# Performance work log

Hardware: AMD Instinct MI355X
Metric: run time of the kernel (lower is better)

## Reference

```python
import functools
import jax, jax.numpy as jnp
from jax import lax

D_MODEL = 1024
BATCH = 32
SEQ = 256
DEPTH = 1
DEC_BATCH = 8
DEC_SEQ = 1024
PAST_LEN = 256

GRID_W = 64
N_HEADS = 8
N_KV_HEADS = 2
HEAD_DIM = 64
GROUP = N_HEADS // N_KV_HEADS
ATTN_W = N_HEADS * HEAD_DIM
KV_W = N_KV_HEADS * HEAD_DIM
WINDOW = 128
ATTN_SCALE = HEAD_DIM ** -0.5
ROPE_BASE = 10000.0
ROPE_PAIRS_AXIS = HEAD_DIM // 4
D_RNN = 512
N_RNN_BLOCKS = 8
RNN_BLOCK = D_RNN // N_RNN_BLOCKS
CONV_W = 4
CONV_LEFT = 2
RG_C = 8.0
D_MIX = ATTN_W + D_RNN
D_IN = ATTN_W + 2 * KV_W + 2 * D_RNN
N_MOD = 6
PEER_HEADS = 8
N_KEYS = 128
N_EXPERTS = N_KEYS * N_KEYS
PEER_DQ = 256
PEER_TOPK = 16
PEER_BLOCK = 128
EPS = 1e-6


def rms_norm(x, g):
    xf = x.astype(jnp.float32)
    y = xf * lax.rsqrt(jnp.mean(xf * xf, axis=-1, keepdims=True) + EPS)
    return (y * g.astype(jnp.float32)).astype(x.dtype)


def modulated_norm(x, g, shift, scale):
    return rms_norm(x, g) * (1 + scale) + shift


def adaln_mods(cvec, w_mod, b_mod):
    m = jnp.einsum('...d,de->...e', jax.nn.silu(cvec), w_mod) + b_mod
    return jnp.split(m, N_MOD, axis=-1)


def centred_dwconv(x, conv_w, conv_b):
    S = x.shape[1]
    xp = jnp.pad(x, ((0, 0), (CONV_LEFT, CONV_W - 1 - CONV_LEFT), (0, 0)))
    y = conv_b
    for j in range(CONV_W):
        y = y + xp[:, j:j + S] * conv_w[j]
    return y


def mixer_inputs(h, w_in, conv_w, conv_b):
    B, S = h.shape[:2]
    p = jnp.einsum('bsd,dp->bsp', h, w_in)
    q, k, v, xr, yg = jnp.split(p, [ATTN_W, ATTN_W + KV_W, ATTN_W + 2 * KV_W, ATTN_W + 2 * KV_W + D_RNN], axis=-1)
    q = q.reshape(B, S, N_HEADS, HEAD_DIM)
    k = k.reshape(B, S, N_KV_HEADS, HEAD_DIM)
    v = v.reshape(B, S, N_KV_HEADS, HEAD_DIM)
    xr = centred_dwconv(xr, conv_w, conv_b)
    return q, k, v, xr, yg


def block_diag(x, w):
    xb = x.reshape(x.shape[:-1] + (N_RNN_BLOCKS, RNN_BLOCK))
    return jnp.einsum('bsnc,ncd->bsnd', xb, w).reshape(x.shape)


def _lin_combine(left, right):
    a1, b1 = left
    a2, b2 = right
    return (a1 * a2, a2 * b1 + b2)


def rglru_direction(xr, w_a, b_a, w_i, b_i, lam, h0, reverse):
    xf = xr.astype(jnp.float32)
    r = jax.nn.sigmoid(block_diag(xf, w_a) + b_a)
    gi = jax.nn.sigmoid(block_diag(xf, w_i) + b_i)
    log_a = -RG_C * r * jax.nn.softplus(-lam.astype(jnp.float32))
    a = jnp.exp(log_a)
    b = jnp.sqrt(-jnp.expm1(2.0 * log_a)) * gi * xf
    a_cum, b_cum = lax.associative_scan(_lin_combine, (a, b), reverse=reverse, axis=1)
    return a_cum * h0[:, None, :].astype(jnp.float32) + b_cum


def rglru_mixer(xr, yg, rg_w_a, rg_b_a, rg_w_i, rg_b_i, rg_lambda, h0_f, h0_b):
    hf = rglru_direction(xr, rg_w_a[0], rg_b_a[0], rg_w_i[0], rg_b_i[0], rg_lambda[0], h0_f, False)
    hb = rglru_direction(xr, rg_w_a[1], rg_b_a[1], rg_w_i[1], rg_b_i[1], rg_lambda[1], h0_b, True)
    o = ((hf + hb) * jax.nn.gelu(yg.astype(jnp.float32))).astype(xr.dtype)
    return o, hf[:, -1], hb[:, 0]


def axial_rope(rows):
    row = jnp.repeat(jnp.arange(rows, dtype=jnp.float32), GRID_W)
    col = jnp.tile(jnp.arange(GRID_W, dtype=jnp.float32), rows)
    inv = ROPE_BASE ** (-jnp.arange(ROPE_PAIRS_AXIS, dtype=jnp.float32) / ROPE_PAIRS_AXIS)
    ang = jnp.concatenate([row[:, None] * inv, col[:, None] * inv], axis=-1)
    return jnp.cos(ang), jnp.sin(ang)


def apply_rope(x, cos, sin):
    xf = x.astype(jnp.float32)
    c = cos[None, :, None, :]
    s = sin[None, :, None, :]
    x1, x2 = xf[..., :HEAD_DIM // 2], xf[..., HEAD_DIM // 2:]
    return jnp.concatenate([x1 * c - x2 * s, x2 * c + x1 * s], axis=-1).astype(x.dtype)


def context_attention(q, k, v, sink):
    B, S = q.shape[:2]
    qg = q.reshape(B, S, N_KV_HEADS, GROUP, HEAD_DIM)
    s = jnp.einsum('bqkgd,bckd->bkgqc', qg, k).astype(jnp.float32) * ATTN_SCALE
    sk = jnp.broadcast_to(sink.astype(jnp.float32).reshape(1, N_KV_HEADS, GROUP, 1, 1), s.shape[:-1] + (1,))
    p = jax.nn.softmax(jnp.concatenate([s, sk], axis=-1), axis=-1)[..., :-1]
    o = jnp.einsum('bkgqc,bckd->bqkgd', p.astype(v.dtype), v)
    return o.reshape(B, S, ATTN_W)


def band_blocks(t, nb):
    B = t.shape[0]
    tp = jnp.pad(t, ((0, 0), (WINDOW, WINDOW), (0, 0), (0, 0))).reshape(B, nb + 2, WINDOW, N_KV_HEADS, HEAD_DIM)
    return jnp.concatenate([tp[:, :-2], tp[:, 1:-1], tp[:, 2:]], axis=2)


def latent_attention(q, k, v, sink, *, cos, sin, k_ctx, v_ctx):
    B, S = q.shape[:2]
    nb = S // WINDOW
    q = apply_rope(q, cos, sin)
    k = apply_rope(k, cos, sin)
    qb = q.reshape(B, nb, WINDOW, N_KV_HEADS, GROUP, HEAD_DIM)
    k_band = band_blocks(k, nb)
    v_band = band_blocks(v, nb)
    s_band = jnp.einsum('bnqkgd,bnckd->bkgnqc', qb, k_band).astype(jnp.float32) * ATTN_SCALE
    s_ctx = jnp.einsum('bnqkgd,bckd->bkgnqc', qb, k_ctx).astype(jnp.float32) * ATTN_SCALE
    blk = jnp.arange(nb)[:, None, None]
    qpos = blk * WINDOW + jnp.arange(WINDOW)[None, :, None]
    kpos = (blk - 1) * WINDOW + jnp.arange(3 * WINDOW)[None, None, :]
    mask = (jnp.abs(qpos - kpos) <= WINDOW) & (kpos >= 0) & (kpos < S)
    s_band = jnp.where(mask, s_band, -jnp.inf)
    sk = jnp.broadcast_to(sink.astype(jnp.float32).reshape(1, N_KV_HEADS, GROUP, 1, 1, 1), s_ctx.shape[:-1] + (1,))
    p = jax.nn.softmax(jnp.concatenate([s_band, s_ctx, sk], axis=-1), axis=-1)
    n_band = 3 * WINDOW
    n_ctx = k_ctx.shape[1]
    p_band = p[..., :n_band].astype(v.dtype)
    p_ctx = p[..., n_band:n_band + n_ctx].astype(v.dtype)
    o = (jnp.einsum('bkgnqc,bnckd->bnqkgd', p_band, v_band)
         + jnp.einsum('bkgnqc,bckd->bnqkgd', p_ctx, v_ctx))
    return o.reshape(B, S, ATTN_W)


def peer(h, w_query, sub_keys, u_tab, v_tab):
    B, S, D = h.shape
    xt = h.reshape((B * S) // PEER_BLOCK, PEER_BLOCK, D)

    def retrieve(xb):
        q = jnp.einsum('td,dhq->thq', xb, w_query)
        q1, q2 = jnp.split(q, 2, axis=-1)
        s1 = jnp.einsum('thq,hkq->thk', q1, sub_keys[:, 0]).astype(jnp.float32)
        s2 = jnp.einsum('thq,hkq->thk', q2, sub_keys[:, 1]).astype(jnp.float32)
        v1, i1 = lax.top_k(s1, PEER_TOPK)
        v2, i2 = lax.top_k(s2, PEER_TOPK)
        cand = (v1[..., :, None] + v2[..., None, :]).reshape(PEER_BLOCK, PEER_HEADS, PEER_TOPK * PEER_TOPK)
        cid = (i1[..., :, None] * N_KEYS + i2[..., None, :]).reshape(PEER_BLOCK, PEER_HEADS, PEER_TOPK * PEER_TOPK)
        best, pos = lax.top_k(cand, PEER_TOPK)
        eid = jnp.take_along_axis(cid, pos, axis=-1)
        g = jax.nn.softmax(best, axis=-1)
        u = jnp.take(u_tab, eid, axis=0)
        act = jax.nn.gelu(jnp.einsum('td,thkd->thk', xb, u).astype(jnp.float32))
        vv = jnp.take(v_tab, eid, axis=0)
        return jnp.einsum('thk,thkd->td', (g * act).astype(vv.dtype), vv)

    return lax.map(retrieve, xt).reshape(B, S, D)


def trunk_layer(x, mods, lw, attend, h0_f, h0_b):
    (g_mix, g_ffn, w_in, conv_w, conv_b, rg_w_a, rg_b_a, rg_w_i, rg_b_i, rg_lambda,
     attn_sink, w_out, pq, psk, pu, pv) = lw
    sh1, sc1, ga1, sh2, sc2, ga2 = mods
    h = modulated_norm(x, g_mix, sh1, sc1)
    q, k, v, xr, yg = mixer_inputs(h, w_in, conv_w, conv_b)
    o_att = attend(q, k, v, attn_sink)
    o_rnn, hf, hb = rglru_mixer(xr, yg, rg_w_a, rg_b_a, rg_w_i, rg_b_i, rg_lambda, h0_f, h0_b)
    mix = jnp.concatenate([o_att, o_rnn.astype(o_att.dtype)], axis=-1)
    x = x + ga1 * jnp.einsum('bsm,md->bsd', mix, w_out)
    h2 = modulated_norm(x, g_ffn, sh2, sc2)
    x = x + ga2 * peer(h2, pq, psk, pu, pv)
    return x, k, v, hf, hb


def setup_inputs(seed: int = 0) -> dict:
    key = jax.random.key(seed)
    ks = jax.random.split(key, 32)
    f32 = jnp.float32
    nrm = lambda k, shape, s: jax.random.normal(k, shape, f32) * s
    a0 = jax.random.uniform(ks[13], (DEPTH, 2, D_RNN), f32, 0.9, 0.999)
    sig = a0 ** (1.0 / RG_C)
    rg_lambda = jnp.log(sig) - jnp.log1p(-sig)
    return {
        "x_prompt": nrm(ks[0], (BATCH, SEQ, D_MODEL), 1.0),
        "x_sample": nrm(ks[1], (DEC_BATCH, DEC_SEQ, D_MODEL), 1.0),
        "cache_k": nrm(ks[2], (DEC_BATCH, DEPTH, PAST_LEN, N_KV_HEADS, HEAD_DIM), 1.0),
        "cache_v": nrm(ks[3], (DEC_BATCH, DEPTH, PAST_LEN, N_KV_HEADS, HEAD_DIM), 1.0),
        "state_rnn": nrm(ks[4], (DEC_BATCH, DEPTH, 2, D_RNN), 0.5),
        "c": nrm(ks[5], (DEC_BATCH, D_MODEL), 1.0),
        "c_ctx": nrm(ks[6], (D_MODEL,), 1.0),
        "w_mod": nrm(ks[7], (DEPTH, D_MODEL, N_MOD * D_MODEL), 0.5 * D_MODEL ** -0.5),
        "b_mod": nrm(ks[8], (DEPTH, N_MOD * D_MODEL), 0.02),
        "g_norm_mix": 1.0 + nrm(ks[9], (DEPTH, D_MODEL), 0.1),
        "g_norm_ffn": 1.0 + nrm(ks[10], (DEPTH, D_MODEL), 0.1),
        "w_in": nrm(ks[11], (DEPTH, D_MODEL, D_IN), D_MODEL ** -0.5),
        "conv_w": nrm(ks[12], (DEPTH, CONV_W, D_RNN), CONV_W ** -0.5),
        "conv_b": nrm(ks[14], (DEPTH, D_RNN), 0.02),
        "rg_w_a": nrm(ks[15], (DEPTH, 2, N_RNN_BLOCKS, RNN_BLOCK, RNN_BLOCK), RNN_BLOCK ** -0.5),
        "rg_b_a": nrm(ks[16], (DEPTH, 2, D_RNN), 0.02),
        "rg_w_i": nrm(ks[17], (DEPTH, 2, N_RNN_BLOCKS, RNN_BLOCK, RNN_BLOCK), RNN_BLOCK ** -0.5),
        "rg_b_i": nrm(ks[18], (DEPTH, 2, D_RNN), 0.02),
        "rg_lambda": rg_lambda,
        "attn_sink": nrm(ks[19], (DEPTH, N_HEADS), 0.5),
        "w_out": nrm(ks[20], (DEPTH, D_MIX, D_MODEL), D_MIX ** -0.5),
        "peer_w_query": nrm(ks[21], (DEPTH, D_MODEL, PEER_HEADS, PEER_DQ), D_MODEL ** -0.5),
        "peer_sub_keys": nrm(ks[22], (DEPTH, PEER_HEADS, 2, N_KEYS, PEER_DQ // 2), (PEER_DQ // 2) ** -0.5),
        "peer_u": nrm(ks[23], (DEPTH, N_EXPERTS, D_MODEL), D_MODEL ** -0.5),
        "peer_v": nrm(ks[24], (DEPTH, N_EXPERTS, D_MODEL), PEER_HEADS ** -0.5),
        "g_final": 1.0 + nrm(ks[25], (D_MODEL,), 0.1),
    }


def reference(x_prompt, x_sample, cache_k, cache_v, state_rnn, c, c_ctx, w_mod, b_mod,
              g_norm_mix, g_norm_ffn, w_in, conv_w, conv_b, rg_w_a, rg_b_a, rg_w_i, rg_b_i,
              rg_lambda, attn_sink, w_out, peer_w_query, peer_sub_keys, peer_u, peer_v, g_final):
    n_lat = x_sample.shape[1]
# ... rest of the reference not shown
```

## Files before the change

### kernel.hip

```cpp
#include <hip/hip_runtime.h>
#include <cstdio>
#include <cstdint>

#ifndef MK_DUP
#define MK_DUP -1
#endif
#ifndef MK_DRY_SKIP
#define MK_DRY_SKIP 0
#endif
#ifndef MK_N_LAUNCHES
#define MK_N_LAUNCHES 1
#endif

namespace pg8 {
#define PG8_LAS __attribute__((address_space(3)))
typedef unsigned short bf16_t;
typedef short bf16x8 __attribute__((ext_vector_type(8)));
typedef float f32x4 __attribute__((ext_vector_type(4)));
typedef unsigned u32x4 __attribute__((ext_vector_type(4)));
typedef unsigned u32x2 __attribute__((ext_vector_type(2)));
constexpr int BM = 256, BK = 64, HALF = 128, HTB = HALF * BK * 2, STAGE_BYTES = 8 * HTB, NXCD = 8, WGM = 8;

__host__ __device__ __forceinline__ int lds_byte(int r, int c) { const int st = (r >> 4) * 2 + (c >> 5), rr = r & 15, cc = c & 31, ob = rr * 64 + cc * 2; return st * 1024 + (ob ^ (((ob >> 9) & 1) << 5)); }
__host__ __device__ __forceinline__ void stage_rc(int b, int& R, int& C) { const int st = b / 1024, sb = b % 1024, swz = sb ^ (((sb >> 9) & 1) << 5); R = (st >> 1) * 16 + swz / 64; C = (st & 1) * 32 + (swz % 64) / 2; }
// ... 752 lines not shown
    const int S = lat ? SEQ_L : SEQ_C, tokbase = lat ? NCTX + seq * SEQ_L : seq * SEQ_C, nchunk = S / 128;
    unsigned char* hb = F.lds + dirh * RL_HALF;
    float* XC32 = (float*)hb; unsigned char* XCB = hb + RL_XCB;
    f32x2* AGG = (f32x2*)(F.lds + RL_AGG) + dirh * 256; float* CARRY = (float*)(F.lds + RL_CARRY) + dirh * 64; const float* CW = (const float*)(F.lds + RL_CW);
    const unsigned char* WG = F.lds + RL_WG + dirh * 16384;
    const bf16* XR = (const bf16*)(F.ws + WS_XR) + (size_t)tokbase * 512 + n * 64;
    float* HX = (float*)(F.ws + (REV ? WS_H : WS_HF)) + (size_t)tokbase * 512 + n * 64;
    const int t = F.tid & 255, c8 = t & 7, tg = t >> 3;
    float ba[2], bi[2], sp8[2];
#pragma unroll
    for (int chh = 0; chh < 2; ++chh) { const int pe = dirh * 512 + n * 64 + chh * 32 + r32; ba[chh] = -LOG2E * F.in[I_RGBA][pe]; bi[chh] = -LOG2E * F.in[I_RGBI][pe];
        const float nl = -F.in[I_RGLAM][pe]; sp8[chh] = -8.f * LOG2E * (nl > 20.f ? nl : log1pf(__expf(nl))); }
    v4u xin[7];
#define RL_XLOAD(c0_) do { _Pragma("unroll") for (int i = 0; i < 7; ++i) { const int pos = (c0_) + 4 * tg - 2 + i; \
        xin[i] = (pos >= 0 && pos < S) ? *(const v4u*)(XR + (size_t)pos * 512 + 8 * c8) : (v4u){0u, 0u, 0u, 0u}; } } while (0)
    RL_XLOAD((REV ? nchunk - 1 : 0) * 128);
    float newcarry[2] = {0.f, 0.f};
    const bool last_tile = REV ? (w4 == 0) : (w4 == 3);
#pragma unroll 1
    for (int k = 0; k < nchunk; ++k) {
        const int c0 = (REV ? nchunk - 1 - k : k) * 128;
        {
            const f32x4 b0 = *(const f32x4*)(CW + 256 + 8 * c8), b1 = *(const f32x4*)(CW + 256 + 8 * c8 + 4);
            f32x4 wt0[4], wt1[4];
#pragma unroll
            for (int tap = 0; tap < 4; ++tap) { wt0[tap] = *(const f32x4*)(CW + tap * 64 + 8 * c8); wt1[tap] = *(const f32x4*)(CW + tap * 64 + 8 * c8 + 4); }
#pragma unroll
            for (int i = 0; i < 4; ++i) {
                f32x4 y0 = b0, y1 = b1;
#pragma unroll
                for (int tap = 0; tap < 4; ++tap) { const v4u x = xin[i + tap];
                    y0[0] += wt0[tap][0] * bflo(x.x); y0[1] += wt0[tap][1] * bfhi(x.x); y0[2] += wt0[tap][2] * bflo(x.y); y0[3] += wt0[tap][3] * bfhi(x.y);
                    y1[0] += wt1[tap][0] * bflo(x.z); y1[1] += wt1[tap][1] * bfhi(x.z); y1[2] += wt1[tap][2] * bflo(x.w); y1[3] += wt1[tap][3] * bfhi(x.w); }
                const int tk = 4 * tg + i;
                *(f32x4*)(XC32 + tk * 64 + 8 * c8) = y0; *(f32x4*)(XC32 + tk * 64 + 8 * c8 + 4) = y1;
                v4u w; w.x = pk2(y0[0], y0[1]); w.y = pk2(y0[2], y0[3]); w.z = pk2(y1[0], y1[1]); w.w = pk2(y1[2], y1[3]);
                *(v4u*)(XCB + tk * 128 + ((c8 ^ (tk & 7)) * 16)) = w; }
        }
        if (k + 1 < nchunk) RL_XLOAD((REV ? nchunk - 2 - k : k + 1) * 128);
        __syncthreads();
        if (k > 0 && last_tile && hi == 0) { CARRY[r32] = newcarry[0]; CARRY[32 + r32] = newcarry[1]; }
        const int tkA = 32 * w4 + r32;
#pragma unroll
        for (int chh = 0; chh < 2; ++chh) {
            const int che = chh * 32 + r32;
            float av[16], bv[16], Apre[4], Bpre[4];
            {
                f32x16 ga, gi;
#pragma unroll
                for (int r = 0; r < 16; ++r) { ga[r] = 0.f; gi[r] = 0.f; }
#pragma unroll
                for (int ks = 0; ks < 4; ++ks) {
                    const bf16x8 af = *(const bf16x8*)(XCB + tkA * 128 + (((2 * ks + hi) ^ (tkA & 7)) * 16));
                    const bf16x8 wa = *(const bf16x8*)(WG + che * 128 + (((2 * ks + hi) ^ (che & 7)) * 16));
                    const bf16x8 wi = *(const bf16x8*)(WG + 8192 + che * 128 + (((2 * ks + hi) ^ (che & 7)) * 16));
                    ga = __builtin_amdgcn_mfma_f32_32x32x16_bf16(af, wa, ga, 0, 0, 0);
                    gi = __builtin_amdgcn_mfma_f32_32x32x16_bf16(af, wi, gi, 0, 0, 0);
                }
#pragma unroll
                for (int r = 0; r < 16; ++r) { const int tk2 = 32 * w4 + crow(r, hi); const float x = XC32[tk2 * 64 + che];
                    const float rg = __builtin_amdgcn_rcpf(1.f + __builtin_amdgcn_exp2f(ga[r] + ba[chh])), ig = __builtin_amdgcn_rcpf(1.f + __builtin_amdgcn_exp2f(gi[r] + bi[chh])), a = __builtin_amdgcn_exp2f(rg * sp8[chh]);
                    av[r] = a; bv[r] = __builtin_amdgcn_sqrtf(fmaxf(1.f - a * a, 0.f)) * ig * x;
                    if ((r & 3) == 3) __builtin_amdgcn_sched_barrier(0); }
                float At, Bt;
                scan_prep<REV>(av, bv, hi, Apre, Bpre, At, Bt);
                if (hi == 0) { f32x2 ab; ab.x = At; ab.y = Bt; AGG[chh * 512 + w4 * 64 + che] = ab; }
            }
            __syncthreads();
            {
                float hin = CARRY[che];
                if (!REV) { for (int t2 = 0; t2 < w4; ++t2) { const f32x2 ab = AGG[chh * 512 + t2 * 64 + che]; hin = ab.x * hin + ab.y; } }
                else { for (int t2 = 3; t2 > w4; --t2) { const f32x2 ab = AGG[chh * 512 + t2 * 64 + che]; hin = ab.x * hin + ab.y; } }
                scan_finish<REV>(av, bv, Apre, Bpre, hin, HX + (size_t)(c0 + 32 * w4) * 512 + che, hi);
                if (last_tile) { const f32x2 ab = AGG[chh * 512 + w4 * 64 + che]; newcarry[chh] = ab.x * hin + ab.y; }
            }
        }
    }
#undef RL_XLOAD
    if (!lat && last_tile && hi == 0) { float* o = F.out + O_NEWRNN + (size_t)(seq * 2 + dirh) * 512 + n * 64; o[r32] = newcarry[0]; o[32 + r32] = newcarry[1]; }
}

__device__ __forceinline__ void rnn_unit(Frame& F, bool lat, int seq, int n) {
    const int tid = F.tid;
    const int S = lat ? SEQ_L : SEQ_C, tokbase = lat ? NCTX + seq * SEQ_L : seq * SEQ_C;
    __syncthreads();
    { float* CW = (float*)(F.lds + RL_CW); float* CARRY = (float*)(F.lds + RL_CARRY);
      if (tid < 320) CW[tid] = tid < 256 ? F.in[I_CONVW][(tid >> 6) * 512 + n * 64 + (tid & 63)] : F.in[I_CONVB][n * 64 + (tid - 256)];
      if (tid < 128) CARRY[tid] = lat ? F.in[I_SRNN][(size_t)(seq * 2 + (tid >> 6)) * 512 + n * 64 + (tid & 63)] : 0.f;
      const bf16* rgw = (const bf16*)(F.ws + WS_RGW);
#pragma unroll
      for (int i = 0; i < 4; ++i) { const int q = tid + 512 * i, ch = q & 7, d = (q >> 3) & 63, gate = (q >> 9) & 1, dir = q >> 10;
          const v4u w = *(const v4u*)(rgw + (size_t)((dir * 8 + n) * 2 + gate) * 4096 + d * 64 + ch * 8);
          *(v4u*)(F.lds + RL_WG + dir * 16384 + gate * 8192 + d * 128 + ((ch ^ (d & 7)) * 16)) = w; } }
    __syncthreads();
    if (F.wave < 4) rnn_dir<false>(F, lat, seq, n); else rnn_dir<true>(F, lat, seq, n);
    __syncthreads();
    { const int c4 = tid & 15, tk = tid >> 4;
      const float* HF = (const float*)(F.ws + WS_HF) + (size_t)tokbase * 512 + n * 64 + 4 * c4;
      const float* HB = (const float*)(F.ws + WS_H) + (size_t)tokbase * 512 + n * 64 + 4 * c4;
      const bf16* YG = (const bf16*)(F.ws + WS_YG) + (size_t)tokbase * 512 + n * 64 + 4 * c4;
      bf16* MIX = (bf16*)(F.ws + WS_MIX) + (size_t)tokbase * DM + 512 + n * 64 + 4 * c4;
      for (int t0 = tk; t0 < S; t0 += 32) {
          const f32x4 a = *(const f32x4*)(HF + (size_t)t0 * 512), b = *(const f32x4*)(HB + (size_t)t0 * 512); const v2u y = *(const v2u*)(YG + (size_t)t0 * 512);
          v2u o; o.x = pk2((a[0] + b[0]) * gelu_fast(bflo(y.x)), (a[1] + b[1]) * gelu_fast(bfhi(y.x))); o.y = pk2((a[2] + b[2]) * gelu_fast(bflo(y.y)), (a[3] + b[3]) * gelu_fast(bfhi(y.y)));
          *(v2u*)(MIX + (size_t)t0 * DM) = o; } }
    __syncthreads();
}

#ifndef MK_P3_TYPES
#define MK_P3_TYPES 15
#endif
__device__ __forceinline__ void p3_phase(Frame& F, int types = 15) {
    const int v = F.vcu;
#pragma unroll 1
    for (int i = 0; i < 832; ++i) {
        int type, idx;
        if (F.G == 256) {
            if (v < 64) { if (i > 0) break; type = 0; idx = v; }
            else { if (i >= 6) break; const int j = v - 64, sl = i >> 1, rep = i & 1; type = 1 + sl;
                const bool extra = sl == 0 ? (j < 64) : (sl == 1 ? (j >= 64 && j < 128) : (j >= 128));
                if (rep && !extra) continue; idx = rep ? 192 + (j - 64 * sl) : j; }
        } else { const int it = v + i * F.G; if (it >= 832) break;
            if (it < 64) { type = 0; idx = it; } else if (it < 320) { type = 1; idx = it - 64; } else if (it < 576) { type = 2; idx = it - 320; } else { type = 3; idx = it - 576; } }
        if (!((types >> type) & 1)) continue;
        const bool lat = type < 2;
        Frame L = F; asm volatile("" : "+v"(L.tid)); L.lane = L.tid & 63;
        asm volatile("" : "+s"(L.ws), "+s"(L.out));
        if ((type & 1) == 0) rnn_unit(L, lat, idx >> 3, idx & 7);
        else { if (lat) attn_unit(L, true, idx >> 5, (idx >> 4) & 1, idx & 15); else attn_unit(L, false, idx >> 3, (idx >> 2) & 1, idx & 3); }
    }
}

__device__ __forceinline__ unsigned key16(unsigned b, unsigned idx) { const unsigned s = (b & 0x8000u) ? (~b & 0xffffu) : (b | 0x8000u); return (s << 16) | idx; }
__device__ __forceinline__ float keyval16(unsigned k) { const unsigned s = k >> 16; const unsigned b = (s & 0x8000u) ? (s & 0x7fffu) : (~s & 0xffffu); return bf2f(b); }
__device__ __forceinline__ unsigned sortable32(float f) { const unsigned u = __builtin_bit_cast(unsigned, f); return (u & 0x80000000u) ? ~u : (u | 0x80000000u); }
template <int CTRL> __device__ __forceinline__ unsigned dppu(unsigned v) { return (unsigned)__builtin_amdgcn_update_dpp(0, (int)v, CTRL, 0xf, 0xf, true); }
template <int CTRL> __device__ __forceinline__ float dppf(float v) { return __builtin_bit_cast(float, __builtin_amdgcn_update_dpp(0, __builtin_bit_cast(int, v), CTRL, 0xf, 0xf, true)); }
__device__ __forceinline__ unsigned umax_(unsigned a, unsigned b) { return a > b ? a : b; }
__device__ __forceinline__ unsigned umin_(unsigned a, unsigned b) { return a < b ? a : b; }
__device__ __forceinline__ unsigned rowmax16u(unsigned x) { x = umax_(x, dppu<0xB1>(x)); x = umax_(x, dppu<0x4E>(x)); x = umax_(x, dppu<0x141>(x)); x = umax_(x, dppu<0x140>(x)); return x; }
__device__ __forceinline__ float rowmax16f(float x) { x = fmaxf(x, dppf<0xB1>(x)); x = fmaxf(x, dppf<0x4E>(x)); x = fmaxf(x, dppf<0x141>(x)); x = fmaxf(x, dppf<0x140>(x)); return x; }
__device__ __forceinline__ float rowsum16f(float x) { x += dppf<0xB1>(x); x += dppf<0x4E>(x); x += dppf<0x141>(x); x += dppf<0x140>(x); return x; }
__device__ __forceinline__ int rowsum16i(int x) { x += (int)dppu<0xB1>((unsigned)x); x += (int)dppu<0x4E>((unsigned)x); x += (int)dppu<0x141>((unsigned)x); x += (int)dppu<0x140>((unsigned)x); return x; }
#define CEX(a, b) do { const unsigned _h = umax_(a, b), _l = umin_(a, b); a = _h; b = _l; } while (0)

#ifndef P7_NCH
#define P7_NCH 8
#endif
constexpr int P7_CSH = (P7_NCH == 4 ? 12 : (P7_NCH == 8 ? 11 : (P7_NCH == 16 ? 10 : 9)));
constexpr int P7_WL = 16384;
constexpr int P7_TL = 0, P7_TE = 1024, P7_TG = 3072, P7_LE = 5120, P7_LG = 7168, P7_LSU = 9216, P7_LQ = 11264, P7_H2Q = 12160, P7_HST = 16256;
static_assert(P7_LQ + 512 <= P7_H2Q && (P7_H2Q % 16) == 0 && P7_HST + 16 <= P7_WL && P7_WL * 8 <= RING_BYTES, "P7 LDS map");

#define TK_KEYS(R, raw, kb) unsigned R##0 = key16(raw.x & 0xffffu, (kb) + 0), R##1 = key16(raw.x >> 16, (kb) + 1), R##2 = key16(raw.y & 0xffffu, (kb) + 2), R##3 = key16(raw.y >> 16, (kb) + 3), \
        R##4 = key16(raw.z & 0xffffu, (kb) + 4), R##5 = key16(raw.z >> 16, (kb) + 5), R##6 = key16(raw.w & 0xffffu, (kb) + 6), R##7 = key16(raw.w >> 16, (kb) + 7)
#define TK_SORT8(R) do { CEX(R##0, R##1); CEX(R##2, R##3); CEX(R##4, R##5); CEX(R##6, R##7); CEX(R##0, R##2); CEX(R##1, R##3); CEX(R##4, R##6); CEX(R##5, R##7); CEX(R##1, R##2); CEX(R##5, R##6); \
        CEX(R##0, R##4); CEX(R##1, R##5); CEX(R##2, R##6); CEX(R##3, R##7); CEX(R##2, R##4); CEX(R##3, R##5); CEX(R##1, R##2); CEX(R##3, R##4); CEX(R##5, R##6); } while (0)
#define TK_POP8(R, KEEP, it) do { const unsigned m_ = rowmax16u(R##0); const bool w_ = R##0 == m_; R##0 = w_ ? R##1 : R##0; R##1 = w_ ? R##2 : R##1; R##2 = w_ ? R##3 : R##2; R##3 = w_ ? R##4 : R##3; \
        R##4 = w_ ? R##5 : R##4; R##5 = w_ ? R##6 : R##5; R##6 = w_ ? R##7 : R##6; R##7 = w_ ? 0u : R##7; KEEP = (k == (it)) ? m_ : KEEP; } while (0)
#define TK_POP4(C, KEEP, it) do { const unsigned m_ = rowmax16u(C[0]); const bool w_ = C[0] == m_; C[0] = w_ ? C[1] : C[0]; C[1] = w_ ? C[2] : C[1]; C[2] = w_ ? C[3] : C[2]; C[3] = w_ ? 0u : C[3]; KEEP = (k == (it)) ? m_ : KEEP; } while (0)
__device__ __forceinline__ void topk_token(const v4u (&rawv)[4], unsigned* TL, int lane, const unsigned ctabp, int* oute, float* outg) {
    const int k = lane & 15, row = lane >> 4;
#pragma unroll
    for (int pp = 0; pp < 2; ++pp) {
        const v4u rawa = rawv[2 * pp], rawb = rawv[2 * pp + 1];
        TK_KEYS(a, rawa, k * 8); TK_KEYS(b, rawb, k * 8);
        TK_SORT8(a); TK_SORT8(b);
        unsigned keepa = 0, keepb = 0;
#pragma unroll
        for (int it = 0; it < 16; ++it) { TK_POP8(a, keepa, it); TK_POP8(b, keepb, it); }
        TL[((2 * pp) * 4 + row) * 16 + k] = keepa; TL[((2 * pp + 1) * 4 + row) * 16 + k] = keepb;
    }
    unsigned ca[4], cb[4];
    const unsigned* LAa = TL + (2 * row) * 16; const unsigned* LBa = TL + (2 * row + 1) * 16;
    const unsigned* LAb = TL + (2 * (4 + row)) * 16; const unsigned* LBb = TL + (2 * (4 + row) + 1) * 16;
#pragma unroll
    for (int s = 0; s < 4; ++s) { const int ij = (int)((ctabp >> (8 * s)) & 0xffu); const bool valid = ij != 255; const int i = (ij >> 4) & 15, j = ij & 15;
        const float sa = keyval16(LAa[i]) + keyval16(LBa[j]), sb = keyval16(LAb[i]) + keyval16(LBb[j]);
        ca[s] = valid ? ((sortable32(sa) & 0xffffff00u) | (unsigned)(i * 16 + j)) : 0u; cb[s] = valid ? ((sortable32(sb) & 0xffffff00u) | (unsigned)(i * 16 + j)) : 0u; }
    CEX(ca[0], ca[1]); CEX(ca[2], ca[3]); CEX(ca[0], ca[2]); CEX(ca[1], ca[3]); CEX(ca[1], ca[2]);
    CEX(cb[0], cb[1]); CEX(cb[2], cb[3]); CEX(cb[0], cb[2]); CEX(cb[1], cb[3]); CEX(cb[1], cb[2]);
    unsigned keepa = 0, keepb = 0;
#pragma unroll
    for (int it = 0; it < 16; ++it) { TK_POP4(ca, keepa, it); TK_POP4(cb, keepb, it); }
    {
        const unsigned kaa = LAa[(keepa >> 4) & 15], kba = LBa[keepa & 15], kab = LAb[(keepb >> 4) & 15], kbb = LBb[keepb & 15];
        const float bva = keyval16(kaa) + keyval16(kba), bvb = keyval16(kab) + keyval16(kbb);
        const float mxa = rowmax16f(bva), mxb = rowmax16f(bvb); const float exa = __expf(bva - mxa), exb = __expf(bvb - mxb); const float sma = rowsum16f(exa), smb = rowsum16f(exb);
        oute[lane] = (int)((kaa & 127u) * 128u + (kba & 127u)); outg[lane] = exa / sma;
        oute[64 + lane] = (int)((kab & 127u) * 128u + (kbb & 127u)); outg[64 + lane] = exb / smb;
    }
}
#undef TK_KEYS
#undef TK_SORT8
#undef TK_POP8
#undef TK_POP4

__device__ __forceinline__ void gl16x4(v4u (&r)[4], unsigned voff, const unsigned char* b0, const unsigned char* b1, const unsigned char* b2, const unsigned char* b3) {
    asm volatile("s_nop 4\n\tglobal_load_dwordx4 %0, %4, %5\n\tglobal_load_dwordx4 %1, %4, %6\n\tglobal_load_dwordx4 %2, %4, %7\n\tglobal_load_dwordx4 %3, %4, %8"
                 : "=&v"(r[0]), "=&v"(r[1]), "=&v"(r[2]), "=&v"(r[3]) : "v"(voff), "s"(b0), "s"(b1), "s"(b2), "s"(b3) : "memory");
}
#define P7_VMWAIT(N, R) asm volatile("s_waitcnt vmcnt(" #N ")" : "+v"(R[0]), "+v"(R[1]), "+v"(R[2]), "+v"(R[3]) :: "memory")
__device__ __forceinline__ int mbcnt64(unsigned long long m) { return (int)__builtin_amdgcn_mbcnt_hi((unsigned)(m >> 32), __builtin_amdgcn_mbcnt_lo((unsigned)m, 0u)); }
__device__ __forceinline__ int rfl(int v) { return __builtin_amdgcn_readfirstlane(v); }
__device__ __forceinline__ float rflf(float v) { return __builtin_bit_cast(float, __builtin_amdgcn_readfirstlane(__builtin_bit_cast(int, v))); }

__device__ __forceinline__ void p7_phase(Frame& F, bool dry) {
    const int lane0 = F.lane, wave = F.wave;
    if (dry && (MK_DRY_SKIP & 16) && wave >= 4) return;
    unsigned char* wl = F.lds + wave * P7_WL;
    unsigned* TL = (unsigned*)(wl + P7_TL); int* TE = (int*)(wl + P7_TE); float* TG = (float*)(wl + P7_TG);
    float* LG = (float*)(wl + P7_LG); float* LSU = (float*)(wl + P7_LSU); unsigned char* H2Q = wl + P7_H2Q; float* HST = (float*)(wl + P7_HST);
    const bf16* SC = (const bf16*)(F.ws + WS_SC); const bf16* H2 = (const bf16*)(F.ws + WS_H);
    const unsigned char* U8 = F.ws + WS_U; const unsigned char* V8 = F.ws + WS_V;
    const float* SU = (const float*)(F.ws + WS_SU); const float* SV = (const float*)(F.ws + WS_SV);
    const float* mods = (const float*)(F.ws + WS_MODS); const float* SSP = (const float*)(F.ws + WS_SSP);
    unsigned ctabp = 0;
#pragma unroll
    for (int s = 0; s < 4; ++s) { const int c = 16 * s + (lane0 & 15); int i, j;
        if (c < 16) { i = 0; j = c; } else if (c < 24) { i = 1; j = c - 16; } else if (c < 29) { i = 2; j = c - 24; } else if (c < 33) { i = 3; j = c - 29; } else if (c < 36) { i = 4; j = c - 33; }
        else if (c < 38) { i = 5; j = c - 36; } else if (c < 40) { i = 6; j = c - 38; } else if (c < 42) { i = 7; j = c - 40; } else if (c < 50) { i = c - 34; j = 0; } else { i = -1; j = 0; }
        ctabp |= (unsigned)(i < 0 ? 255 : i * 16 + j) << (8 * s); }
    const int ntg = NTOK / (F.G * NWAVES * 4);
#pragma unroll 1
    for (int tg = 0; tg < ntg; ++tg) {
        const int tok0 = (F.vcu * ntg + tg) * (NWAVES * 4) + wave * 4;
        int lane = F.lane; asm volatile("" : "+v"(lane));
        {
            v4u craw[4], nraw[4]; v4u ch0, ch1, nh0, nh1;
#define P7_TLOAD(R, H0, H1, tk) do { const bf16* sp_ = SC + (size_t)(tk) * 2048 + (lane >> 4) * 128 + (lane & 15) * 8; \
                _Pragma("unroll") for (int ps = 0; ps < 4; ++ps) R[ps] = *(const v4u*)(sp_ + ps * 512); \
                H0 = *(const v4u*)(H2 + (size_t)(tk) * DM + 16 * lane); H1 = *(const v4u*)(H2 + (size_t)(tk) * DM + 16 * lane + 8); } while (0)
            P7_TLOAD(craw, ch0, ch1, tok0);
#pragma unroll 1
            for (int s = 0; s < 4; ++s) {
                if (s < 3) P7_TLOAD(nraw, nh0, nh1, tok0 + s + 1);
                const int tokc = tok0 + s;
                const f32x4* spp = (const f32x4*)(SSP + (size_t)tokc * 16); const f32x4 q0 = spp[0], q1 = spp[1], q2 = spp[2], q3 = spp[3];
                const float* shp = mods + (size_t)mod_index(tokc) * MODW + 3 * DM + 16 * lane;
                const f32x4 sh0 = *(const f32x4*)(shp), sh1 = *(const f32x4*)(shp + 4), sh2v = *(const f32x4*)(shp + 8), sh3 = *(const f32x4*)(shp + 12);
                unsigned ctab_ = ctabp; asm volatile("" : "+v"(ctab_));
                topk_token(craw, TL, lane, ctab_, TE + s * 128, TG + s * 128);
                const v4u a = ch0, b = ch1;
                const float ssr = ((q0[0] + q0[1]) + (q0[2] + q0[3])) + ((q1[0] + q1[1]) + (q1[2] + q1[3])) + ((q2[0] + q2[1]) + (q2[2] + q2[3])) + ((q3[0] + q3[1]) + (q3[2] + q3[3]));
                const float rstd = 1.f / sqrtf(ssr * (1.f / DM) + EPS);
                float hv[16];
                hv[0] = bflo(a.x); hv[1] = bfhi(a.x); hv[2] = bflo(a.y); hv[3] = bfhi(a.y); hv[4] = bflo(a.z); hv[5] = bfhi(a.z); hv[6] = bflo(a.w); hv[7] = bfhi(a.w);
                hv[8] = bflo(b.x); hv[9] = bfhi(b.x); hv[10] = bflo(b.y); hv[11] = bfhi(b.y); hv[12] = bflo(b.z); hv[13] = bfhi(b.z); hv[14] = bflo(b.w); hv[15] = bfhi(b.w);
#pragma unroll
                for (int i = 0; i < 4; ++i) { hv[i] = hv[i] * rstd + sh0[i]; hv[4 + i] = hv[4 + i] * rstd + sh1[i]; hv[8 + i] = hv[8 + i] * rstd + sh2v[i]; hv[12 + i] = hv[12 + i] * rstd + sh3[i]; }
                float am = 0.f;
#pragma unroll
                for (int i = 0; i < 16; ++i) am = fmaxf(am, fabsf(hv[i]));
                am = wave_max(am);
                const float inv = am > 0.f ? 119.f / am : 0.f;
                if (lane == 0) HST[s] = am * (1.f / 119.f);
                v4u qv;
#pragma unroll
                for (int j = 0; j < 4; ++j) { unsigned w = 0;
#pragma unroll
                    for (int i = 0; i < 4; ++i) { int q = (int)rintf(hv[4 * j + i] * inv); w |= ((unsigned)q & 0xffu) << (8 * i); }
                    qv[j] = w; }
                *(v4u*)(H2Q + s * 1024 + 16 * lane) = qv;
#pragma unroll
                for (int ps = 0; ps < 4; ++ps) craw[ps] = nraw[ps];
                ch0 = nh0; ch1 = nh1;
            }
#undef P7_TLOAD
        }
        {
            unsigned* LEO = (unsigned*)(wl + P7_LE);
            int ee0[4], ee1[4]; float gg0[4], gg1[4], us0[4], us1[4], vs0[4], vs1[4];
#pragma unroll
            for (int s = 0; s < 4; ++s) { ee0[s] = TE[s * 128 + lane]; ee1[s] = TE[s * 128 + 64 + lane]; gg0[s] = TG[s * 128 + lane]; gg1[s] = TG[s * 128 + 64 + lane]; }
#pragma unroll
            for (int s = 0; s < 4; ++s) { us0[s] = SU[ee0[s]]; us1[s] = SU[ee1[s]]; vs0[s] = SV[ee0[s]]; vs1[s] = SV[ee1[s]]; }
#pragma unroll
            for (int s = 0; s < 4; ++s) { const int e0 = ee0[s], e1 = ee1[s]; const int c0 = e0 >> P7_CSH, c1 = e1 >> P7_CSH; int base = s * 128;
#pragma unroll
                for (int c = 0; c < P7_NCH; ++c) {
                    const unsigned long long m0 = __ballot(c0 == c), m1 = __ballot(c1 == c);
                    const int n0 = __popcll(m0), n = n0 + __popcll(m1);
                    if (c0 == c) { const int p = base + mbcnt64(m0); LEO[p] = (unsigned)e0 << 9; LG[p] = gg0[s] * vs0[s]; LSU[p] = us0[s]; }
                    if (c1 == c) { const int p = base + n0 + mbcnt64(m1); LEO[p] = (unsigned)e1 << 9; LG[p] = gg1[s] * vs1[s]; LSU[p] = us1[s]; }
                    base += n;
                } }
        }
        typedef __attribute__((address_space(1))) v4u GV4;
        if (!(dry && (MK_DRY_SKIP & 1))) {
            int lane_u = F.lane; asm volatile("" : "+v"(lane_u));
            const int su = lane_u >> 4, ju = lane_u & 15; const unsigned j16 = 16u * (unsigned)ju;
            const unsigned* LEOs = (const unsigned*)(wl + P7_LE) + su * 128; float* LGs = LG + su * 128; const float* LSUs = LSU + su * 128;
            const unsigned long long u8i = (unsigned long long)U8;
            unsigned hh[2][4], hl[2][4];
#pragma unroll
            for (int i = 0; i < 2; ++i) { const v4u ha = *(const v4u*)(H2Q + su * 1024 + 512 * i + 32 * ju), hb = *(const v4u*)(H2Q + su * 1024 + 512 * i + 32 * ju + 16);
#pragma unroll
                for (int w = 0; w < 4; ++w) { unsigned lo16[2], hi16[2];
#pragma unroll
                    for (int h = 0; h < 2; ++h) { const unsigned d = (w < 2 ? ha : hb)[2 * (w & 1) + h];
                        const unsigned t = ((d & 0x7f7f7f7fu) + 0x08080808u) ^ (d & 0x80808080u);
                        unsigned l = (t & 0x0f0f0f0fu) ^ 0x08080808u, g = (t >> 4) & 0x0f0f0f0fu;
                        l = (l | (l >> 4)) & 0x00ff00ffu; l = (l | (l >> 8)) & 0xffffu; g = (g | (g >> 4)) & 0x00ff00ffu; g = (g | (g >> 8)) & 0xffffu;
                        lo16[h] = l; hi16[h] = g; }
                    hl[i][w] = lo16[0] | (lo16[1] << 16); hh[i][w] = hi16[0] | (hi16[1] << 16); } }
            const float hs = HST[su];
            const bool b0 = (ju & 1) != 0, b1 = (ju & 2) != 0; const int rr = ju & 3;
            v4u A[4][2], B[4][2], C[4][2], D[4][2];
#define P7_ULOAD(R, t) do { const v4u eo_ = *(const v4u*)(LEOs + 4 * (t)); \
            _Pragma("unroll") for (int r = 0; r < 4; ++r) { unsigned o_ = eo_[r] + j16; asm volatile("" : "+v"(o_)); \
                R[r][0] = *(const GV4*)(u8i + o_); R[r][1] = *(const GV4*)(u8i + o_ + 256); } \
            __builtin_amdgcn_sched_barrier(0); } while (0)
#define P7_SCOMP_U(R, t) do { const float su_ = LSUs[4 * (t) + rr], g_ = LGs[4 * (t) + rr]; int p_[4]; \
                _Pragma("unroll") for (int r = 0; r < 4; ++r) { int ah = 0, al = 0; \
                    _Pragma("unroll") for (int i = 0; i < 2; ++i) { _Pragma("unroll") for (int w = 0; w < 4; ++w) { \
                        ah = __builtin_amdgcn_sdot8((int)hh[i][w], (int)R[r][i][w], ah, false); al = __builtin_amdgcn_sdot8((int)hl[i][w], (int)R[r][i][w], al, false); } } \
                    p_[r] = 16 * ah + al; } \
                const int q01 = (b0 ? p_[1] : p_[0]) + (int)dppu<0xB1>((unsigned)(b0 ? p_[0] : p_[1])); const int q23 = (b0 ? p_[3] : p_[2]) + (int)dppu<0xB1>((unsigned)(b0 ? p_[2] : p_[3])); \
                int q_ = (b1 ? q23 : q01) + (int)dppu<0x4E>((unsigned)(b1 ? q01 : q23)); q_ += (int)dppu<0x128>((unsigned)q_); q_ += (int)dppu<0x124>((unsigned)q_); \
                const float dotf = (float)q_ * (hs * su_); LGs[4 * (t) + rr] = g_ * gelu_fast(dotf); } while (0)
            P7_ULOAD(A, 0); P7_ULOAD(B, 1); P7_ULOAD(C, 2);
#pragma unroll 1
            for (int t = 0; t < 28; t += 4) {
                P7_ULOAD(D, t + 3); P7_SCOMP_U(A, t);
                P7_ULOAD(A, t + 4); P7_SCOMP_U(B, t + 1);
                P7_ULOAD(B, t + 5); P7_SCOMP_U(C, t + 2);
                P7_ULOAD(C, t + 6); P7_SCOMP_U(D, t + 3);
                asm volatile("" ::: "memory");
            }
            P7_ULOAD(D, 31); P7_SCOMP_U(A, 28); P7_SCOMP_U(B, 29); P7_SCOMP_U(C, 30); P7_SCOMP_U(D, 31);
#undef P7_SCOMP_U
#undef P7_ULOAD
        }
        float cscale; int sumq8;
        {
            int lane_q = F.lane; asm volatile("" : "+v"(lane_q));
            const int sq = lane_q >> 4, jq = lane_q & 15;
            const float* lg = LG + sq * 128 + 8 * jq; const f32x4 c0 = *(const f32x4*)lg, c1 = *(const f32x4*)(lg + 4);
            float m = fmaxf(fmaxf(fmaxf(fabsf(c0[0]), fabsf(c0[1])), fmaxf(fabsf(c0[2]), fabsf(c0[3]))), fmaxf(fmaxf(fabsf(c1[0]), fabsf(c1[1])), fmaxf(fabsf(c1[2]), fabsf(c1[3]))));
            m = rowmax16f(m);
            cscale = m * (1.f / 127.f); const float iv = m > 0.f ? 127.f / m : 0.f;
            v2u w; w.x = 0u; w.y = 0u;
#pragma unroll
            for (int k = 0; k < 4; ++k) { w.x |= ((unsigned)(int)rintf(c0[k] * iv) & 0xffu) << (8 * k); w.y |= ((unsigned)(int)rintf(c1[k] * iv) & 0xffu) << (8 * k); }
            *(v2u*)(wl + P7_LQ + (sq * 32 + 2 * jq) * 4) = w;
            int sq8 = 0;
#pragma unroll
            for (int k = 0; k < 4; ++k) sq8 += (int)rintf(c0[k] * iv) + (int)rintf(c1[k] * iv);
            sumq8 = 8 * rowsum16i(sq8);
        }
        int acc[64];
#pragma unroll
        for (int i = 0; i < 64; ++i) acc[i] = 0;
        if (!(dry && (MK_DRY_SKIP & 2))) {
            int lane_v = F.lane; asm volatile("" : "+v"(lane_v));
            const int sv_ = lane_v >> 4, jv = lane_v & 15; const unsigned j16 = 16u * (unsigned)jv;
            const unsigned* LEOs = (const unsigned*)(wl + P7_LE) + sv_ * 128; const int* LQs = (const int*)(wl + P7_LQ) + sv_ * 32;
            const unsigned long long v8i = (unsigned long long)V8;
            v4u A[4][2], B[4][2], C[4][2];
#define P7_VLOAD(R, t) do { const v4u eo_ = *(const v4u*)(LEOs + 4 * (t)); \
            _Pragma("unroll") for (int r = 0; r < 4; ++r) { unsigned o_ = eo_[r] + j16; asm volatile("" : "+v"(o_)); \
                R[r][0] = *(const GV4*)(v8i + o_); R[r][1] = *(const GV4*)(v8i + o_ + 256); } \
            __builtin_amdgcn_sched_barrier(0); } while (0)
#define P7_SCOMP_V(R, t) do { const int cq_ = LQs[(t)]; \
                _Pragma("unroll") for (int i = 0; i < 2; ++i) { _Pragma("unroll") for (int w = 0; w < 4; ++w) { \
                    const unsigned x_ = __builtin_amdgcn_perm(R[1][i][w], R[0][i][w], 0x05010400u), y_ = __builtin_amdgcn_perm(R[1][i][w], R[0][i][w], 0x07030602u); \
                    const unsigned c_ = __builtin_amdgcn_perm(R[3][i][w], R[2][i][w], 0x05010400u), e_ = __builtin_amdgcn_perm(R[3][i][w], R[2][i][w], 0x07030602u); \
                    unsigned tb_[4]; tb_[0] = __builtin_amdgcn_perm(c_, x_, 0x05040100u); tb_[1] = __builtin_amdgcn_perm(c_, x_, 0x07060302u); tb_[2] = __builtin_amdgcn_perm(e_, y_, 0x05040100u); tb_[3] = __builtin_amdgcn_perm(e_, y_, 0x07060302u); \
                    _Pragma("unroll") for (int b = 0; b < 4; ++b) { \
                        acc[32 * i + 8 * w + 2 * b]     = __builtin_amdgcn_sdot4((int)(tb_[b] & 0x0f0f0f0fu), cq_, acc[32 * i + 8 * w + 2 * b], false); \
                        acc[32 * i + 8 * w + 2 * b + 1] = __builtin_amdgcn_sdot4((int)((tb_[b] >> 4) & 0x0f0f0f0fu), cq_, acc[32 * i + 8 * w + 2 * b + 1], false); } } } } while (0)
            P7_VLOAD(A, 0); P7_VLOAD(B, 1);
#pragma unroll 1
            for (int t = 0; t < 30; t += 3) {
                P7_VLOAD(C, t + 2); P7_SCOMP_V(A, t);
                P7_VLOAD(A, t + 3); P7_SCOMP_V(B, t + 1);
                P7_VLOAD(B, t + 4); P7_SCOMP_V(C, t + 2);
                asm volatile("" ::: "memory");
            }
            P7_SCOMP_V(A, 30); P7_SCOMP_V(B, 31);
#undef P7_SCOMP_V
#undef P7_VLOAD
        }
        {
            int lane_f = F.lane; asm volatile("" : "+v"(lane_f));
            const int sf = lane_f >> 4, jf = lane_f & 15; const int tok = tok0 + sf;
            const float* xrow = F.out + O_Y + (size_t)tok * DM + 32 * jf;
            const float* ga2 = mods + (size_t)mod_index(tok0) * MODW + 5 * DM + 32 * jf;
            const float* gf = F.in[I_GFINAL] + 32 * jf;
            float* yrow = dry ? (float*)(F.ws + WS_MIX) + (size_t)(tok & 8191) * DM + 32 * jf : F.out + O_Y + (size_t)tok * DM + 32 * jf;
            float xs[64]; float ss = 0.f;
#pragma unroll
            for (int i = 0; i < 2; ++i) {
#pragma unroll
                for (int hh_ = 0; hh_ < 2; ++hh_) { f32x4 xv[4], gv[4];
#pragma unroll
                    for (int q = 0; q < 4; ++q) { xv[q] = *(const f32x4*)(xrow + 512 * i + 16 * hh_ + 4 * q); gv[q] = *(const f32x4*)(ga2 + 512 * i + 16 * hh_ + 4 * q); }
#pragma unroll
                    for (int q = 0; q < 4; ++q)
#pragma unroll
                        for (int k = 0; k < 4; ++k) { const int ci = 32 * i + 16 * hh_ + 4 * q + k; const float t = xv[q][k] + gv[q][k] * ((float)(acc[ci] - sumq8) * cscale); xs[ci] = t; ss += t * t; }
                    asm volatile("" ::: "memory"); } }
            const float rstd = 1.f / sqrtf(rowsum16f(ss) * (1.f / DM) + EPS);
#pragma unroll
            for (int i = 0; i < 2; ++i) {
#pragma unroll
                for (int hh_ = 0; hh_ < 2; ++hh_) { f32x4 gfv[4];
#pragma unroll
                    for (int q = 0; q < 4; ++q) gfv[q] = *(const f32x4*)(gf + 512 * i + 16 * hh_ + 4 * q);
#pragma unroll
                    for (int q = 0; q < 4; ++q) { f32x4 o;
#pragma unroll
                        for (int k = 0; k < 4; ++k) o[k] = xs[32 * i + 16 * hh_ + 4 * q + k] * rstd * gfv[q][k];
                        *(f32x4*)(yrow + 512 * i + 16 * hh_ + 4 * q) = o; }
                    asm volatile("" ::: "memory"); } }
        }
    }
}
// ... 80 lines not shown
```

Measured before the change: 635.8 us.

## Restructure PEER top-k first stage as sorting-network merge over full sub-key rows

The first top-k stage of the PEER product-key retrieval is rewritten. Each lane now owns one (token, half) row of 128 sub-key scores, sorts 16-element chunks with a float min/max sorting network and merges them into a running top-16 with bitonic merges. This replaces the older scheme, where keys were spread across 16 lanes and the top 16 were popped one at a time with DPP row-max reductions. All four tokens are processed up front into a per-wave LDS region, and the second stage reads from it. Per-token raw prefetching is removed, and the change relies on packing the index into the low mantissa bits of the bf16 value, so float max/min order these keys correctly.

```diff
diff --git a/kernel.hip b/kernel.hip
--- a/kernel.hip
+++ b/kernel.hip
@@ -928,31 +928,43 @@
 constexpr int P7_TL = 0, P7_TE = 1024, P7_TG = 3072, P7_LE = 5120, P7_LG = 7168, P7_LSU = 9216, P7_LQ = 11264, P7_H2Q = 12160, P7_HST = 16256;
 static_assert(P7_LQ + 512 <= P7_H2Q && (P7_H2Q % 16) == 0 && P7_HST + 16 <= P7_WL && P7_WL * 8 <= RING_BYTES, "P7 LDS map");
 
-#define TK_KEYS(R, raw, kb) unsigned R##0 = key16(raw.x & 0xffffu, (kb) + 0), R##1 = key16(raw.x >> 16, (kb) + 1), R##2 = key16(raw.y & 0xffffu, (kb) + 2), R##3 = key16(raw.y >> 16, (kb) + 3), \
-        R##4 = key16(raw.z & 0xffffu, (kb) + 4), R##5 = key16(raw.z >> 16, (kb) + 5), R##6 = key16(raw.w & 0xffffu, (kb) + 6), R##7 = key16(raw.w >> 16, (kb) + 7)
-#define TK_SORT8(R) do { CEX(R##0, R##1); CEX(R##2, R##3); CEX(R##4, R##5); CEX(R##6, R##7); CEX(R##0, R##2); CEX(R##1, R##3); CEX(R##4, R##6); CEX(R##5, R##7); CEX(R##1, R##2); CEX(R##5, R##6); \
-        CEX(R##0, R##4); CEX(R##1, R##5); CEX(R##2, R##6); CEX(R##3, R##7); CEX(R##2, R##4); CEX(R##3, R##5); CEX(R##1, R##2); CEX(R##3, R##4); CEX(R##5, R##6); } while (0)
-#define TK_POP8(R, KEEP, it) do { const unsigned m_ = rowmax16u(R##0); const bool w_ = R##0 == m_; R##0 = w_ ? R##1 : R##0; R##1 = w_ ? R##2 : R##1; R##2 = w_ ? R##3 : R##2; R##3 = w_ ? R##4 : R##3; \
-        R##4 = w_ ? R##5 : R##4; R##5 = w_ ? R##6 : R##5; R##6 = w_ ? R##7 : R##6; R##7 = w_ ? 0u : R##7; KEEP = (k == (it)) ? m_ : KEEP; } while (0)
+__device__ __forceinline__ float tkval(unsigned k) { return __builtin_bit_cast(float, k & 0xffff0000u); }
+#define TKX(a, b) do { unsigned hi_, lo_; asm("v_max_f32 %0, %1, %2" : "=v"(hi_) : "v"(a), "v"(b)); asm("v_min_f32 %0, %1, %2" : "=v"(lo_) : "v"(a), "v"(b)); a = hi_; b = lo_; } while (0)
+#define TK_SORT16(c) do { TKX(c[0], c[1]); TKX(c[2], c[3]); TKX(c[0], c[2]); TKX(c[1], c[3]); TKX(c[1], c[2]); TKX(c[4], c[5]); TKX(c[6], c[7]); TKX(c[4], c[6]); TKX(c[5], c[7]); TKX(c[5], c[6]); TKX(c[0], c[4]); TKX(c[2], c[6]); TKX(c[2], c[4]); TKX(c[1], c[5]); TKX(c[3], c[7]); TKX(c[3], c[5]); TKX(c[1], c[2]); TKX(c[3], c[4]); TKX(c[5], c[6]); TKX(c[8], c[9]); TKX(c[10], c[11]); TKX(c[8], c[10]); TKX(c[9], c[11]); TKX(c[9], c[10]); TKX(c[12], c[13]); TKX(c[14], c[15]); TKX(c[12], c[14]); TKX(c[13], c[15]); TKX(c[13], c[14]); TKX(c[8], c[12]); TKX(c[10], c[14]); TKX(c[10], c[12]); TKX(c[9], c[13]); TKX(c[11], c[15]); TKX(c[11], c[13]); TKX(c[9], c[10]); TKX(c[11], c[12]); TKX(c[13], c[14]); TKX(c[0], c[8]); TKX(c[4], c[12]); TKX(c[4], c[8]); TKX(c[2], c[10]); TKX(c[6], c[14]); TKX(c[6], c[10]); TKX(c[2], c[4]); TKX(c[6], c[8]); TKX(c[10], c[12]); TKX(c[1], c[9]); TKX(c[5], c[13]); TKX(c[5], c[9]); TKX(c[3], c[11]); TKX(c[7], c[15]); TKX(c[7], c[11]); TKX(c[3], c[5]); TKX(c[7], c[9]); TKX(c[11], c[13]); TKX(c[1], c[2]); TKX(c[3], c[4]); TKX(c[5], c[6]); TKX(c[7], c[8]); TKX(c[9], c[10]); TKX(c[11], c[12]); TKX(c[13], c[14]); } while (0)
+#define TK_BITONIC16(c) do { TKX(c[0], c[8]); TKX(c[1], c[9]); TKX(c[2], c[10]); TKX(c[3], c[11]); TKX(c[4], c[12]); TKX(c[5], c[13]); TKX(c[6], c[14]); TKX(c[7], c[15]); TKX(c[0], c[4]); TKX(c[1], c[5]); TKX(c[2], c[6]); TKX(c[3], c[7]); TKX(c[8], c[12]); TKX(c[9], c[13]); TKX(c[10], c[14]); TKX(c[11], c[15]); TKX(c[0], c[2]); TKX(c[1], c[3]); TKX(c[4], c[6]); TKX(c[5], c[7]); TKX(c[8], c[10]); TKX(c[9], c[11]); TKX(c[12], c[14]); TKX(c[13], c[15]); TKX(c[0], c[1]); TKX(c[2], c[3]); TKX(c[4], c[5]); TKX(c[6], c[7]); TKX(c[8], c[9]); TKX(c[10], c[11]); TKX(c[12], c[13]); TKX(c[14], c[15]); } while (0)
+__device__ __forceinline__ void topk_stage1(const bf16* SC, int tok0, int lane, unsigned* TL4) {
+    const v4u* src = (const v4u*)(SC + (size_t)(tok0 + (lane >> 4)) * 2048 + (lane & 15) * 128);
+    unsigned T[16];
+#pragma unroll
+    for (int ch = 0; ch < 8; ++ch) {
+        const v4u r0 = src[2 * ch], r1 = src[2 * ch + 1];
+        unsigned c[16];
+#pragma unroll
+        for (int m = 0; m < 4; ++m) { c[2 * m] = (r0[m] << 16) | (unsigned)(16 * ch + 2 * m); c[2 * m + 1] = (r0[m] & 0xffff0000u) | (unsigned)(16 * ch + 2 * m + 1);
+                                      c[8 + 2 * m] = (r1[m] << 16) | (unsigned)(16 * ch + 8 + 2 * m); c[8 + 2 * m + 1] = (r1[m] & 0xffff0000u) | (unsigned)(16 * ch + 8 + 2 * m + 1); }
+        TK_SORT16(c);
+        if (ch == 0) {
+#pragma unroll
+            for (int i = 0; i < 16; ++i) T[i] = c[i];
+        } else {
+#pragma unroll
+            for (int i = 0; i < 16; ++i) { unsigned m_; asm("v_max_f32 %0, %1, %2" : "=v"(m_) : "v"(T[i]), "v"(c[15 - i])); T[i] = m_; }
+            TK_BITONIC16(T);
+        }
+    }
+    v4u* dst = (v4u*)(TL4 + lane * 16);
+#pragma unroll
+    for (int q = 0; q < 4; ++q) { v4u o; o.x = T[4 * q]; o.y = T[4 * q + 1]; o.z = T[4 * q + 2]; o.w = T[4 * q + 3]; dst[q] = o; }
+}
 #define TK_POP4(C, KEEP, it) do { const unsigned m_ = rowmax16u(C[0]); const bool w_ = C[0] == m_; C[0] = w_ ? C[1] : C[0]; C[1] = w_ ? C[2] : C[1]; C[2] = w_ ? C[3] : C[2]; C[3] = w_ ? 0u : C[3]; KEEP = (k == (it)) ? m_ : KEEP; } while (0)
-__device__ __forceinline__ void topk_token(const v4u (&rawv)[4], unsigned* TL, int lane, const unsigned ctabp, int* oute, float* outg) {
+__device__ __forceinline__ void topk_stage2(const unsigned* TL, int lane, const unsigned ctabp, int* oute, float* outg) {
     const int k = lane & 15, row = lane >> 4;
-#pragma unroll
-    for (int pp = 0; pp < 2; ++pp) {
-        const v4u rawa = rawv[2 * pp], rawb = rawv[2 * pp + 1];
-        TK_KEYS(a, rawa, k * 8); TK_KEYS(b, rawb, k * 8);
-        TK_SORT8(a); TK_SORT8(b);
-        unsigned keepa = 0, keepb = 0;
-#pragma unroll
-        for (int it = 0; it < 16; ++it) { TK_POP8(a, keepa, it); TK_POP8(b, keepb, it); }
-        TL[((2 * pp) * 4 + row) * 16 + k] = keepa; TL[((2 * pp + 1) * 4 + row) * 16 + k] = keepb;
-    }
     unsigned ca[4], cb[4];
     const unsigned* LAa = TL + (2 * row) * 16; const unsigned* LBa = TL + (2 * row + 1) * 16;
     const unsigned* LAb = TL + (2 * (4 + row)) * 16; const unsigned* LBb = TL + (2 * (4 + row) + 1) * 16;
 #pragma unroll
     for (int s = 0; s < 4; ++s) { const int ij = (int)((ctabp >> (8 * s)) & 0xffu); const bool valid = ij != 255; const int i = (ij >> 4) & 15, j = ij & 15;
-        const float sa = keyval16(LAa[i]) + keyval16(LBa[j]), sb = keyval16(LAb[i]) + keyval16(LBb[j]);
+        const float sa = tkval(LAa[i]) + tkval(LBa[j]), sb = tkval(LAb[i]) + tkval(LBb[j]);
         ca[s] = valid ? ((sortable32(sa) & 0xffffff00u) | (unsigned)(i * 16 + j)) : 0u; cb[s] = valid ? ((sortable32(sb) & 0xffffff00u) | (unsigned)(i * 16 + j)) : 0u; }
     CEX(ca[0], ca[1]); CEX(ca[2], ca[3]); CEX(ca[0], ca[2]); CEX(ca[1], ca[3]); CEX(ca[1], ca[2]);
     CEX(cb[0], cb[1]); CEX(cb[2], cb[3]); CEX(cb[0], cb[2]); CEX(cb[1], cb[3]); CEX(cb[1], cb[2]);
@@ -961,15 +973,12 @@
     for (int it = 0; it < 16; ++it) { TK_POP4(ca, keepa, it); TK_POP4(cb, keepb, it); }
     {
         const unsigned kaa = LAa[(keepa >> 4) & 15], kba = LBa[keepa & 15], kab = LAb[(keepb >> 4) & 15], kbb = LBb[keepb & 15];
-        const float bva = keyval16(kaa) + keyval16(kba), bvb = keyval16(kab) + keyval16(kbb);
+        const float bva = tkval(kaa) + tkval(kba), bvb = tkval(kab) + tkval(kbb);
         const float mxa = rowmax16f(bva), mxb = rowmax16f(bvb); const float exa = __expf(bva - mxa), exb = __expf(bvb - mxb); const float sma = rowsum16f(exa), smb = rowsum16f(exb);
         oute[lane] = (int)((kaa & 127u) * 128u + (kba & 127u)); outg[lane] = exa / sma;
         oute[64 + lane] = (int)((kab & 127u) * 128u + (kbb & 127u)); outg[64 + lane] = exb / smb;
     }
 }
-#undef TK_KEYS
-#undef TK_SORT8
-#undef TK_POP8
 #undef TK_POP4
 
 __device__ __forceinline__ void gl16x4(v4u (&r)[4], unsigned voff, const unsigned char* b0, const unsigned char* b1, const unsigned char* b2, const unsigned char* b3) {
@@ -985,7 +994,7 @@
     const int lane0 = F.lane, wave = F.wave;
     if (dry && (MK_DRY_SKIP & 16) && wave >= 4) return;
     unsigned char* wl = F.lds + wave * P7_WL;
-    unsigned* TL = (unsigned*)(wl + P7_TL); int* TE = (int*)(wl + P7_TE); float* TG = (float*)(wl + P7_TG);
+    int* TE = (int*)(wl + P7_TE); float* TG = (float*)(wl + P7_TG);
     float* LG = (float*)(wl + P7_LG); float* LSU = (float*)(wl + P7_LSU); unsigned char* H2Q = wl + P7_H2Q; float* HST = (float*)(wl + P7_HST);
     const bf16* SC = (const bf16*)(F.ws + WS_SC); const bf16* H2 = (const bf16*)(F.ws + WS_H);
     const unsigned char* U8 = F.ws + WS_U; const unsigned char* V8 = F.ws + WS_V;
@@ -1003,20 +1012,20 @@
         const int tok0 = (F.vcu * ntg + tg) * (NWAVES * 4) + wave * 4;
         int lane = F.lane; asm volatile("" : "+v"(lane));
         {
-            v4u craw[4], nraw[4]; v4u ch0, ch1, nh0, nh1;
-#define P7_TLOAD(R, H0, H1, tk) do { const bf16* sp_ = SC + (size_t)(tk) * 2048 + (lane >> 4) * 128 + (lane & 15) * 8; \
-                _Pragma("unroll") for (int ps = 0; ps < 4; ++ps) R[ps] = *(const v4u*)(sp_ + ps * 512); \
-                H0 = *(const v4u*)(H2 + (size_t)(tk) * DM + 16 * lane); H1 = *(const v4u*)(H2 + (size_t)(tk) * DM + 16 * lane + 8); } while (0)
-            P7_TLOAD(craw, ch0, ch1, tok0);
+            unsigned* TL4 = (unsigned*)(wl + P7_LE);
+            topk_stage1(SC, tok0, lane, TL4);
+            v4u ch0, ch1, nh0, nh1;
+#define P7_TLOAD(H0, H1, tk) do { H0 = *(const v4u*)(H2 + (size_t)(tk) * DM + 16 * lane); H1 = *(const v4u*)(H2 + (size_t)(tk) * DM + 16 * lane + 8); } while (0)
+            P7_TLOAD(ch0, ch1, tok0);
 #pragma unroll 1
             for (int s = 0; s < 4; ++s) {
-                if (s < 3) P7_TLOAD(nraw, nh0, nh1, tok0 + s + 1);
+                if (s < 3) P7_TLOAD(nh0, nh1, tok0 + s + 1);
                 const int tokc = tok0 + s;
                 const f32x4* spp = (const f32x4*)(SSP + (size_t)tokc * 16); const f32x4 q0 = spp[0], q1 = spp[1], q2 = spp[2], q3 = spp[3];
                 const float* shp = mods + (size_t)mod_index(tokc) * MODW + 3 * DM + 16 * lane;
                 const f32x4 sh0 = *(const f32x4*)(shp), sh1 = *(const f32x4*)(shp + 4), sh2v = *(const f32x4*)(shp + 8), sh3 = *(const f32x4*)(shp + 12);
                 unsigned ctab_ = ctabp; asm volatile("" : "+v"(ctab_));
-                topk_token(craw, TL, lane, ctab_, TE + s * 128, TG + s * 128);
+                topk_stage2(TL4 + s * 256, lane, ctab_, TE + s * 128, TG + s * 128);
                 const v4u a = ch0, b = ch1;
                 const float ssr = ((q0[0] + q0[1]) + (q0[2] + q0[3])) + ((q1[0] + q1[1]) + (q1[2] + q1[3])) + ((q2[0] + q2[1]) + (q2[2] + q2[3])) + ((q3[0] + q3[1]) + (q3[2] + q3[3]));
                 const float rstd = 1.f / sqrtf(ssr * (1.f / DM) + EPS);
@@ -1038,8 +1047,6 @@
                     for (int i = 0; i < 4; ++i) { int q = (int)rintf(hv[4 * j + i] * inv); w |= ((unsigned)q & 0xffu) << (8 * i); }
                     qv[j] = w; }
                 *(v4u*)(H2Q + s * 1024 + 16 * lane) = qv;
-#pragma unroll
-                for (int ps = 0; ps < 4; ++ps) craw[ps] = nraw[ps];
                 ch0 = nh0; ch1 = nh1;
             }
 #undef P7_TLOAD
```

Result: faster. 619.6 us (-2.5%).
